# Optimization experiments

Measured on AMD Instinct MI355X. Metric: run time of the kernel, lower is better.

Reference implementation:

```python
"""Hybrid decoder trunk: DEPTH post-norm (DeepNorm) layers, each a macaron sandwich
  x <- LN(alpha*x + 0.5*SwiGLU_1(x))
  x <- LN(alpha*x + HybridMixer(x))
  x <- LN(alpha*x + 0.5*SwiGLU_2(x))
HybridMixer: one combined input projection whose columns are partitioned into two
parallel head groups reading the same normalised input:
  group A: causal sliding-window (128) grouped-query softmax attention with rotary
           positions and learned per-head attention sinks, evaluated on banded blocks;
  group B: multi-scale retention (per-head exponential decay, RetNet rotation),
           chunkwise-recurrent form, per-head GroupNorm and swish output gate.
Head-group outputs are concatenated and mapped by one output projection.
Input  x: (BATCH, SEQ, D_MODEL) float32.  Output: (BATCH, SEQ, D_MODEL).
"""
import jax, jax.numpy as jnp
from jax import lax

D_MODEL = 1024
BATCH = 8
SEQ = 4096
DEPTH = 4

HEAD_DIM = 64
ATTN_Q_HEADS = D_MODEL // (2 * HEAD_DIM)
ATTN_KV_HEADS = max(1, ATTN_Q_HEADS // 4)
RET_HEADS = D_MODEL // (2 * HEAD_DIM)
ATTN_WIDTH = ATTN_Q_HEADS * HEAD_DIM
KV_WIDTH = ATTN_KV_HEADS * HEAD_DIM
RET_WIDTH = RET_HEADS * HEAD_DIM
MIX_WIDTH = ATTN_WIDTH + RET_WIDTH
IN_SPLITS = (ATTN_WIDTH,
             ATTN_WIDTH + KV_WIDTH,
             ATTN_WIDTH + 2 * KV_WIDTH,
             ATTN_WIDTH + 2 * KV_WIDTH + RET_WIDTH,
             ATTN_WIDTH + 2 * KV_WIDTH + 2 * RET_WIDTH,
             ATTN_WIDTH + 2 * KV_WIDTH + 3 * RET_WIDTH)
IN_WIDTH = ATTN_WIDTH + 2 * KV_WIDTH + 4 * RET_WIDTH
WINDOW = 128
ATTN_BLOCK = 128
RET_CHUNK = 128
ROPE_THETA = 10000.0
RET_THETA = 10000.0
D_FF = ((8 * D_MODEL // 3 + 127) // 128) * 128
LN_EPS = 1e-5
GN_EPS = 1e-6
DEEPNORM_ALPHA = (2 * DEPTH) ** 0.25
DEEPNORM_BETA = (8 * DEPTH) ** -0.25


def layer_norm(x, g, b):
    xf = x.astype(jnp.float32)
    mu = jnp.mean(xf, axis=-1, keepdims=True)
    var = jnp.mean(jnp.square(xf - mu), axis=-1, keepdims=True)
    return ((xf - mu) * lax.rsqrt(var + LN_EPS)).astype(x.dtype) * g + b


def swiglu_ffn(x, w_gu, w_down):
    a, u = jnp.split(x @ w_gu, 2, axis=-1)
    return (jax.nn.silu(a) * u) @ w_down


def rope_tables(seq):
    pos = jnp.arange(seq, dtype=jnp.float32)
    inv_freq = ROPE_THETA ** (-jnp.arange(0, HEAD_DIM, 2, dtype=jnp.float32) / HEAD_DIM)
    ang = pos[:, None] * inv_freq[None, :]
    return jnp.cos(ang), jnp.sin(ang)


def retention_rotation_tables(seq):
    pos = jnp.arange(seq, dtype=jnp.float32)
    ang_freq = 1.0 / (RET_THETA ** jnp.linspace(0.0, 1.0, HEAD_DIM // 2, dtype=jnp.float32))
    ang = pos[:, None] * ang_freq[None, :]
    return jnp.cos(ang), jnp.sin(ang)


def apply_rope(x, cos, sin):
    c = cos[:, None, :].astype(x.dtype)
    s = sin[:, None, :].astype(x.dtype)
    x1, x2 = jnp.split(x, 2, axis=-1)
    return jnp.concatenate([x1 * c - x2 * s, x2 * c + x1 * s], axis=-1)


def apply_pair_rotation(x, cos, sin):
    c = cos[:, None, :].astype(x.dtype)
    s = sin[:, None, :].astype(x.dtype)
    xe = x[..., 0::2]
    xo = x[..., 1::2]
    return jnp.stack([xe * c - xo * s, xo * c + xe * s], axis=-1).reshape(x.shape)


def sliding_window_sink_attention(q, k, v, sinks):
    B, S, Hq, D = q.shape
    Hkv = k.shape[2]
    G = Hq // Hkv
    C = ATTN_BLOCK
    N = S // C
    qb = (q * (HEAD_DIM ** -0.5)).reshape(B, N, C, Hkv, G, D)

    def with_prev_block(t):
        tb = t.reshape(B, N, C, Hkv, D)
        prev = jnp.pad(tb, ((0, 0), (1, 0), (0, 0), (0, 0), (0, 0)))[:, :-1]
        return jnp.concatenate([prev, tb], axis=2)

    kk = with_prev_block(k)
    vv = with_prev_block(v)
    s = jnp.einsum('bnqhgd,bnkhd->bnhgqk', qb, kk).astype(jnp.float32)
    q_idx = jnp.arange(C)[:, None]
    k_rel = jnp.arange(2 * C)[None, :] - C
    rel = q_idx - k_rel
    band = (rel >= 0) & (rel < WINDOW)
    valid = (jnp.arange(N)[:, None] * C + k_rel) >= 0
    mask = band[None, :, :] & valid[:, None, :]
    s = jnp.where(mask[None, :, None, None, :, :], s, -jnp.inf)
    sink = sinks.astype(jnp.float32).reshape(Hkv, G)[None, None, :, :, None, None]
    m = jnp.maximum(jnp.max(s, axis=-1, keepdims=True), sink)
    p = jnp.exp(s - m)
    denom = jnp.sum(p, axis=-1, keepdims=True) + jnp.exp(sink - m)
    o = jnp.einsum('bnhgqk,bnkhd->bnqhgd', (p / denom).astype(v.dtype), vv)
    return o.reshape(B, S, Hq * D)


def multiscale_retention(q, k, v, gate):
    B, S, H, D = q.shape
    C = RET_CHUNK
    N = S // C
    log_gamma = jnp.log1p(-jnp.exp2(-5.0 - jnp.arange(H, dtype=jnp.float32)))
    idx = jnp.arange(C, dtype=jnp.float32)
    diff = idx[:, None] - idx[None, :]
    decay = jnp.where(diff[None] >= 0,
                      jnp.exp(jnp.maximum(diff, 0.0)[None] * log_gamma[:, None, None]), 0.0)
    w_k = jnp.exp((C - 1.0 - idx)[None, :] * log_gamma[:, None])
    w_q = jnp.exp((idx + 1.0)[None, :] * log_gamma[:, None])
    g_chunk = jnp.exp(C * log_gamma)
    qc = q.reshape(B, N, C, H, D)
    kc = k.reshape(B, N, C, H, D)
    vc = v.reshape(B, N, C, H, D)
    scores = jnp.einsum('bnihd,bnjhd->bnhij', qc, kc) * decay
    intra = jnp.einsum('bnhij,bnjhe->bnihe', scores, vc)
    kv = jnp.einsum('bnjhd,hj,bnjhe->bnhde', kc, w_k, vc)

    def step(state, kv_n):
        return state * g_chunk[None, :, None, None] + kv_n, state

    init = jnp.zeros((B, H, D, D), dtype=kv.dtype)
    _, states = lax.scan(step, init, jnp.moveaxis(kv, 1, 0))
    states = jnp.moveaxis(states, 0, 1)
    cross = jnp.einsum('bnihd,hi,bnhde->bnihe', qc, w_q, states)
    o = (intra + cross).reshape(B, S, H, D).astype(jnp.float32)
    mu = jnp.mean(o, axis=-1, keepdims=True)
    var = jnp.mean(jnp.square(o - mu), axis=-1, keepdims=True)
    o = ((o - mu) * lax.rsqrt(var + GN_EPS)).reshape(B, S, H * D).astype(gate.dtype)
    return jax.nn.silu(gate) * o


def hybrid_mixer(x, w_in, w_out, sinks, rope_cos, rope_sin, ret_cos, ret_sin):
    B, S, _ = x.shape
    h = x @ w_in
    qa, ka, va, qr, kr, vr, gr = jnp.split(h, IN_SPLITS, axis=-1)
    qa = apply_rope(qa.reshape(B, S, ATTN_Q_HEADS, HEAD_DIM), rope_cos, rope_sin)
    ka = apply_rope(ka.reshape(B, S, ATTN_KV_HEADS, HEAD_DIM), rope_cos, rope_sin)
    va = va.reshape(B, S, ATTN_KV_HEADS, HEAD_DIM)
    y_attn = sliding_window_sink_attention(qa, ka, va, sinks)
    qr = apply_pair_rotation(qr.reshape(B, S, RET_HEADS, HEAD_DIM), ret_cos, ret_sin)
    kr = apply_pair_rotation(kr.reshape(B, S, RET_HEADS, HEAD_DIM), ret_cos, ret_sin) * (HEAD_DIM ** -0.5)
    y_ret = multiscale_retention(qr, kr, vr.reshape(B, S, RET_HEADS, HEAD_DIM), gr)
    return jnp.concatenate([y_attn, y_ret], axis=-1) @ w_out


def setup_inputs(seed: int = 0) -> dict:
    key = jax.random.key(seed)
    ks = jax.random.split(key, 16)
    f32 = jnp.float32
    x = jax.random.normal(ks[0], (BATCH, SEQ, D_MODEL), f32)
    col_scale = jnp.concatenate([
        jnp.ones((ATTN_WIDTH + KV_WIDTH,), f32),
        jnp.full((KV_WIDTH,), DEEPNORM_BETA, f32),
        jnp.ones((2 * RET_WIDTH,), f32),
        jnp.full((RET_WIDTH,), DEEPNORM_BETA, f32),
        jnp.ones((RET_WIDTH,), f32)])
    w_in = jax.random.normal(ks[1], (DEPTH, D_MODEL, IN_WIDTH), f32) * (D_MODEL ** -0.5) * col_scale
    w_out = jax.random.normal(ks[2], (DEPTH, MIX_WIDTH, D_MODEL), f32) * (MIX_WIDTH ** -0.5) * DEEPNORM_BETA
    attn_sinks = 0.5 * jax.random.normal(ks[3], (DEPTH, ATTN_Q_HEADS), f32)
    ffn1_w_gu = jax.random.normal(ks[4], (DEPTH, D_MODEL, 2 * D_FF), f32) * (D_MODEL ** -0.5) * DEEPNORM_BETA
    ffn1_w_down = jax.random.normal(ks[5], (DEPTH, D_FF, D_MODEL), f32) * (D_FF ** -0.5) * DEEPNORM_BETA
    ffn2_w_gu = jax.random.normal(ks[6], (DEPTH, D_MODEL, 2 * D_FF), f32) * (D_MODEL ** -0.5) * DEEPNORM_BETA
    ffn2_w_down = jax.random.normal(ks[7], (DEPTH, D_FF, D_MODEL), f32) * (D_FF ** -0.5) * DEEPNORM_BETA
    ln1_g = 1.0 + 0.02 * jax.random.normal(ks[8], (DEPTH, D_MODEL), f32)
    ln1_b = 0.02 * jax.random.normal(ks[9], (DEPTH, D_MODEL), f32)
    ln2_g = 1.0 + 0.02 * jax.random.normal(ks[10], (DEPTH, D_MODEL), f32)
    ln2_b = 0.02 * jax.random.normal(ks[11], (DEPTH, D_MODEL), f32)
    ln3_g = 1.0 + 0.02 * jax.random.normal(ks[12], (DEPTH, D_MODEL), f32)
    ln3_b = 0.02 * jax.random.normal(ks[13], (DEPTH, D_MODEL), f32)
    return {"x": x, "w_in": w_in, "w_out": w_out, "attn_sinks": attn_sinks,
            "ffn1_w_gu": ffn1_w_gu, "ffn1_w_down": ffn1_w_down,
            "ffn2_w_gu": ffn2_w_gu, "ffn2_w_down": ffn2_w_down,
            "ln1_g": ln1_g, "ln1_b": ln1_b, "ln2_g": ln2_g, "ln2_b": ln2_b,
            "ln3_g": ln3_g, "ln3_b": ln3_b}


def reference(x, w_in, w_out, attn_sinks, ffn1_w_gu, ffn1_w_down, ffn2_w_gu, ffn2_w_down,
              ln1_g, ln1_b, ln2_g, ln2_b, ln3_g, ln3_b):
    S = x.shape[1]
    rope_cos, rope_sin = rope_tables(S)
    ret_cos, ret_sin = retention_rotation_tables(S)
    for l in range(DEPTH):
        x = layer_norm(DEEPNORM_ALPHA * x + 0.5 * swiglu_ffn(x, ffn1_w_gu[l], ffn1_w_down[l]),
                       ln1_g[l], ln1_b[l])
        x = layer_norm(DEEPNORM_ALPHA * x + hybrid_mixer(x, w_in[l], w_out[l], attn_sinks[l],
                                                         rope_cos, rope_sin, ret_cos, ret_sin),
                       ln2_g[l], ln2_b[l])
        x = layer_norm(DEEPNORM_ALPHA * x + 0.5 * swiglu_ffn(x, ffn2_w_gu[l], ffn2_w_down[l]),
                       ln3_g[l], ln3_b[l])
    return x
```

## Files before the change

### kernel.hip

```cpp
#include <hip/hip_runtime.h>
#include <hip/hip_cooperative_groups.h>
#include <cstdio>
#include <cstdint>
namespace cg = cooperative_groups;
#ifndef MK_ONE_LAUNCH
#define MK_ONE_LAUNCH 1
#endif
namespace pg8 {
#define PG8_LAS __attribute__((address_space(3)))
typedef unsigned short bf16_t;
typedef short bf16x8 __attribute__((ext_vector_type(8)));
typedef float f32x4 __attribute__((ext_vector_type(4)));
typedef unsigned u32x4 __attribute__((ext_vector_type(4)));
constexpr int BM = 256, BK = 64, HALF = 128, HTB = HALF * BK * 2  , STAGE_BYTES = 8 * HTB, NXCD = 8, WGM = 8;

__host__ __device__ __forceinline__ int lds_byte(int r, int c) { const int st = (r >> 4) * 2 + (c >> 5), rr = r & 15, cc = c & 31, ob = rr * 64 + cc * 2; return st * 1024 + (ob ^ (((ob >> 9) & 1) << 5)); }
__host__ __device__ __forceinline__ void stage_rc(int b, int& R, int& C) { const int st = b / 1024, sb = b % 1024, swz = sb ^ (((sb >> 9) & 1) << 5); R = (st >> 1) * 16 + swz / 64; C = (st & 1) * 32 + (swz % 64) / 2; }
__host__ __device__ __forceinline__ int perm32(int rho) { const int n = rho >> 4, i = rho & 15; return 8 * (i >> 2) + 4 * n + (i & 3); }

struct Unit { int pm, pn; };
struct Gemm { const bf16_t* A; const bf16_t* Bt; int M, N, K; };

struct StaticOrder {
    int nM, nN, nwg, G, c;
// ... 129 lines not shown
            PG8_WAIT_V(6); PG8_BAR; PG8_MMA(1, 1, At, B1); PG8_BAR;
            PG8_LDB(B0, 1, 0); PG8_SCHED; PG8_LDA(At, 1, 0); PG8_STAGE(PG8_SA(0, 1), a2 + hstep, voffA);
            PG8_WAIT_L(8); PG8_BAR; PG8_WAIT_L(0); PG8_MMA(0, 0, At, B0); PG8_BAR; PG8_SCHED;
            PG8_LDB(B1, 1, 1); PG8_STAGE(PG8_SB(1, 0), b3, voffB);
            PG8_BAR; PG8_WAIT_L(0); PG8_MMA(0, 1, At, B1); PG8_BAR;
            PG8_LDA(At, 1, 1); PG8_STAGE(PG8_SA(1, 0), a3, voffA);
            PG8_BAR; PG8_WAIT_L(0); PG8_MMA(1, 0, At, B0); PG8_BAR; PG8_SCHED;
            PG8_STAGE(PG8_SB(1, 1), b3 + hstep, voffB);
            PG8_WAIT_V(6); PG8_BAR; PG8_MMA(1, 1, At, B1); PG8_BAR;
            }
        }
        if constexpr (ALIGN_EPI) { if (wr == 0) PG8_BAR; }
        if constexpr (!Epi::AFTER_DRAIN) { int t2_ = threadIdx.x; asm volatile("" : "+v"(t2_)); E(acc, cur, wr, wc, t2_ & 15, (t2_ & 63) >> 4); S.done(cur); }
        if (!has_next) break;
#pragma unroll
        for (int a = 0; a < 2; ++a)
#pragma unroll
            for (int b = 0; b < 2; ++b)
#pragma unroll
                for (int m = 0; m < 4; ++m)
#pragma unroll
                    for (int n = 0; n < 2; ++n) acc[a][b][m][n] = (f32x4){0.f, 0.f, 0.f, 0.f};
        cur = nxt; cA = nA; cB = nB; ++ui;
        if constexpr (ALIGN_EPI) { if (wr == 1) PG8_BAR; }
    }
    PG8_WAIT_V(0);
    if constexpr (!ALIGN_EPI) { if (wr == 0) PG8_BAR; }
    PG8_BAR;
    if constexpr (Epi::AFTER_DRAIN) { E.fused(acc, cur, wr, wc, fr, fq, lds, wid, lane); S.done(cur); }
#undef PG8_SA
#undef PG8_SB
#undef PG8_STAGE
#undef PG8_LDA
#undef PG8_LDB
#undef PG8_MMA
#undef PG8_WAIT_V
#undef PG8_WAIT_L
#undef PG8_BAR
#undef PG8_SCHED
}
}

#define DI __device__ __forceinline__
#define LAS __attribute__((address_space(3)))
typedef unsigned short bf16;
typedef short bf16x8 __attribute__((ext_vector_type(8)));
typedef short s16x4 __attribute__((ext_vector_type(4)));
typedef float f32x4 __attribute__((ext_vector_type(4)));
typedef float f32x2 __attribute__((ext_vector_type(2)));
typedef float f32x16 __attribute__((ext_vector_type(16)));
typedef unsigned u32x4 __attribute__((ext_vector_type(4)));
typedef unsigned u32x2 __attribute__((ext_vector_type(2)));
typedef __bf16 bf16x2_t __attribute__((ext_vector_type(2)));
typedef LAS unsigned char lds_u8;

constexpr int NWAVES = 8, NTHREADS = 512;
constexpr int BATCH = 8, SEQ = 4096, D = 1024, DEPTH = 4, M = BATCH * SEQ;
constexpr int HD = 64, FF = 2816, INW = 2816, GUW = 2 * FF;
constexpr float ALPHA = 1.681792830507429f;
constexpr float LN_EPS = 1e-5f, GN_EPS = 1e-6f;
constexpr float LOG2E = 1.4426950408889634f;
constexpr float QSCALE = 0.125f * LOG2E;

constexpr size_t MiB = 1u << 20;
constexpr size_t WS_TAB = 1 * MiB;
constexpr size_t WS_WGU1 = 4 * MiB, WS_WD1 = 16 * MiB, WS_WGU2 = 22 * MiB, WS_WD2 = 34 * MiB, WS_WIN = 40 * MiB, WS_WOUT = 46 * MiB;
constexpr size_t WS_XB = 48 * MiB;
constexpr size_t WS_HB = 112 * MiB;
constexpr size_t WS_YM = 288 * MiB;
constexpr size_t WS_END = 352 * MiB;
constexpr int LDS_BYTES = 147456;

DI unsigned cvtpk(float lo, float hi) { f32x2 v = {lo, hi}; bf16x2_t b = __builtin_convertvector(v, bf16x2_t); return __builtin_bit_cast(unsigned, b); }
DI float bf2f(unsigned short b) { return __uint_as_float((unsigned)b << 16); }
DI float fast_exp2(float x) { return __builtin_amdgcn_exp2f(x); }
DI float fast_rcp(float x) { return __builtin_amdgcn_rcpf(x); }
DI unsigned pk4_fp8(float a, float b, float c, float d) {
    a = fminf(fmaxf(a, -448.f), 448.f); b = fminf(fmaxf(b, -448.f), 448.f); c = fminf(fmaxf(c, -448.f), 448.f); d = fminf(fmaxf(d, -448.f), 448.f);
    int v = __builtin_amdgcn_cvt_pk_fp8_f32(a, b, 0, false); v = __builtin_amdgcn_cvt_pk_fp8_f32(c, d, v, true); return (unsigned)v;
}
constexpr float WGU_SCALE = 64.f, WD_SCALE = 128.f, H_SCALE = 8.f;
DI float q8(float v) {
    const float a = fabsf(v);
    if (a >= 448.f) return copysignf(448.f, v);
    if (a < 0.015625f) return rintf(v * 512.f) * (1.f / 512.f);
    unsigned u = __float_as_uint(v); u += 0x7FFFFu + ((u >> 20) & 1u); u &= 0xFFF00000u; return __uint_as_float(u);
}
#ifdef EMU_FP8
#define Q8S(v, s) (q8((v) * (s)) * (1.0f / (s)))
#else
#define Q8S(v, s) (v)
#endif
DI float silu_f(float a) { return a * fast_rcp(1.0f + fast_exp2(-a * LOG2E)); }
DI float shx(float v, int mask, int lane) { return __builtin_bit_cast(float, __builtin_amdgcn_ds_bpermute(((lane ^ mask) & 63) << 2, __builtin_bit_cast(int, v))); }
DI float wave_sum(float v, int lane) {
#pragma unroll
    for (int o = 1; o < 64; o <<= 1) v += shx(v, o, lane);
    return v;
}
DI int opaque_tid() { int t = threadIdx.x; asm volatile("" : "+v"(t)); return t; }
DI int crow(int r, int hi) { return (r & 3) + 8 * (r >> 2) + 4 * hi; }
#define MFMA32(a, b, c) __builtin_amdgcn_mfma_f32_32x32x16_bf16((a), (b), (c), 0, 0, 0)

namespace pg8 {
struct EpiSwiGLU {
    static constexpr bool PERM = true, AFTER_DRAIN = false;
    bf16_t* H;
    __device__ __forceinline__ void operator()(const f32x4 (&acc)[2][2][4][2], const Unit& u, int wr, int wc, int fr, int fq) const {
        const int row0 = u.pm * BM + wr * 64 + fr, col0 = u.pn * 128 + wc * 32 + 8 * fq;
#pragma unroll
        for (int ai = 0; ai < 2; ++ai)
#pragma unroll
            for (int m = 0; m < 4; ++m) {
                bf16_t* rowp = H + (size_t)(row0 + ai * HALF + m * 16) * FF + col0;
                float h[8];
#pragma unroll
                for (int n = 0; n < 2; ++n)
#pragma unroll
                    for (int j = 0; j < 4; ++j) h[n * 4 + j] = Q8S(silu_f(acc[ai][0][m][n][j]) * acc[ai][1][m][n][j], 8.0f);
                u32x4 w; w.x = cvtpk(h[0], h[1]); w.y = cvtpk(h[2], h[3]); w.z = cvtpk(h[4], h[5]); w.w = cvtpk(h[6], h[7]);
                *(u32x4*)rowp = w;
            }
    }
};
struct EpiSwiGLU8 {
    static constexpr bool PERM = true, AFTER_DRAIN = false;
    unsigned char* H;
    __device__ __forceinline__ void operator()(const f32x4 (&acc)[2][2][4][2], const Unit& u, int wr, int wc, int fr, int fq) const {
        const int row0 = u.pm * BM + wr * 64 + fr, col0 = u.pn * 128 + wc * 32 + 8 * fq;
        const float is = 1.0f / WGU_SCALE;
#pragma unroll
        for (int ai = 0; ai < 2; ++ai)
#pragma unroll
            for (int m = 0; m < 4; ++m) {
                unsigned char* rowp = H + (size_t)(row0 + ai * HALF + m * 16) * FF + col0;
                float h[8];
#pragma unroll
                for (int n = 0; n < 2; ++n)
#pragma unroll
                    for (int j = 0; j < 4; ++j) h[n * 4 + j] = silu_f(acc[ai][0][m][n][j] * is) * (acc[ai][1][m][n][j] * (is * H_SCALE));
                u32x2 w; w.x = pk4_fp8(h[0], h[1], h[2], h[3]); w.y = pk4_fp8(h[4], h[5], h[6], h[7]);
                *(u32x2*)rowp = w;
            }
    }
};
struct EpiResid {
    static constexpr bool PERM = false, AFTER_DRAIN = false;
    const float* X; float* Y; float s;
    __device__ __forceinline__ void operator()(const f32x4 (&acc)[2][2][4][2], const Unit& u, int wr, int wc, int fr, int fq) const {
        const int col0 = u.pn * BM + wc * 32 + 4 * fq;
#pragma unroll
        for (int ai = 0; ai < 2; ++ai)
#pragma unroll
            for (int m = 0; m < 4; ++m) {
                const size_t off = (size_t)(u.pm * BM + ai * HALF + wr * 64 + m * 16 + fr) * D + col0;
#pragma unroll
                for (int bj = 0; bj < 2; ++bj)
#pragma unroll
                    for (int n = 0; n < 2; ++n) {
                        const f32x4 xv = *(const f32x4*)(X + off + bj * HALF + n * 16);
                        *(f32x4*)(Y + off + bj * HALF + n * 16) = xv * ALPHA + acc[ai][bj][m][n] * s;
                    }
            }
    }
};
struct EpiInProj {
    static constexpr bool PERM = true, AFTER_DRAIN = false;
    bf16_t* O; const float* tab;
    __device__ __forceinline__ void operator()(const f32x4 (&acc)[2][2][4][2], const Unit& u, int wr, int wc, int fr, int fq) const {
        const int pn = u.pn;
        int mode;
        float sc = 1.f;
        if (pn < 2) { mode = 1; sc = QSCALE; } else if (pn == 2) { mode = (wc < 2) ? 1 : 0; } else if (pn < 5) { mode = 2; } else if (pn < 7) { mode = 2; sc = 0.125f; } else if (pn < 9) { mode = 0; } else { mode = 3; }
        const int row0 = u.pm * BM + wr * 64 + fr, col0 = pn * 256 + wc * 64 + 8 * fq;
        const float* rc = tab; const float* rs = tab + SEQ * 32; const float* tc = tab + 2 * SEQ * 32; const float* ts = tab + 3 * SEQ * 32;
#pragma unroll
        for (int ai = 0; ai < 2; ++ai)
#pragma unroll
            for (int m = 0; m < 4; ++m) {
                const int row = row0 + ai * HALF + m * 16, pos = row & (SEQ - 1);
                bf16_t* rowp = O + (size_t)row * INW + col0;
                float o[2][8];
                if (mode == 1) {
#pragma unroll
                    for (int n = 0; n < 2; ++n) {
                        const f32x4 c = *(const f32x4*)(rc + pos * 32 + 8 * fq + 4 * n), s = *(const f32x4*)(rs + pos * 32 + 8 * fq + 4 * n);
#pragma unroll
                        for (int j = 0; j < 4; ++j) { const float x1 = acc[ai][0][m][n][j], x2 = acc[ai][1][m][n][j];
                            o[0][n * 4 + j] = (x1 * c[j] - x2 * s[j]) * sc; o[1][n * 4 + j] = (x2 * c[j] + x1 * s[j]) * sc; }
                    }
                } else if (mode == 2) {
#pragma unroll
                    for (int bj = 0; bj < 2; ++bj)
#pragma unroll
                        for (int n = 0; n < 2; ++n) {
                            const f32x2 c = *(const f32x2*)(tc + pos * 32 + bj * 16 + 4 * fq + 2 * n), s = *(const f32x2*)(ts + pos * 32 + bj * 16 + 4 * fq + 2 * n);
#pragma unroll
                            for (int p = 0; p < 2; ++p) { const float xe = acc[ai][bj][m][n][2 * p], xo = acc[ai][bj][m][n][2 * p + 1];
                                o[bj][n * 4 + 2 * p] = (xe * c[p] - xo * s[p]) * sc; o[bj][n * 4 + 2 * p + 1] = (xo * c[p] + xe * s[p]) * sc; }
                        }
                } else {
#pragma unroll
                    for (int bj = 0; bj < 2; ++bj)
#pragma unroll
                        for (int n = 0; n < 2; ++n)
#pragma unroll
                            for (int j = 0; j < 4; ++j) { const float v = acc[ai][bj][m][n][j]; o[bj][n * 4 + j] = (mode == 3) ? silu_f(v) : v; }
                }
#pragma unroll
                for (int bj = 0; bj < 2; ++bj) {
                    u32x4 w; w.x = cvtpk(o[bj][0], o[bj][1]); w.y = cvtpk(o[bj][2], o[bj][3]); w.z = cvtpk(o[bj][4], o[bj][5]); w.w = cvtpk(o[bj][6], o[bj][7]);
                    *(u32x4*)(rowp + bj * 32) = w;
                }
            }
    }
};
// ... 13 lines not shown
    const int c = lane & 7;
#pragma unroll
    for (int j = 0; j < 4; ++j) { const int n = (lane >> 3) + 8 * j; const LAS float* s = scr + (8 * c) * 33 + n;
        if (f8s == 0.f) {
            u32x4 o; o.x = cvtpk(s[0 * 33], s[1 * 33]); o.y = cvtpk(s[2 * 33], s[3 * 33]); o.z = cvtpk(s[4 * 33], s[5 * 33]); o.w = cvtpk(s[6 * 33], s[7 * 33]);
            *(u32x4*)((bf16*)WT + (size_t)(n0 + n) * K + k0 + 8 * c) = o;
        } else {
            u32x2 o; o.x = pk4_fp8(s[0 * 33] * f8s, s[1 * 33] * f8s, s[2 * 33] * f8s, s[3 * 33] * f8s); o.y = pk4_fp8(s[4 * 33] * f8s, s[5 * 33] * f8s, s[6 * 33] * f8s, s[7 * 33] * f8s);
            *(u32x2*)((unsigned char*)WT + (size_t)(n0 + n) * K + k0 + 8 * c) = o;
        } }
    asm volatile("s_waitcnt lgkmcnt(0)" ::: "memory");
}
DI int src_col(int which, int n0) {
    if (which == 0) { const int pn = n0 >> 8, c = n0 & 255; return (c >> 7) * FF + pn * 128 + (c & 127); }
    if (which == 2) { const int pn = n0 >> 8, c = n0 & 255; return pn * 256 + ((c & 127) >> 5) * 64 + (c >> 7) * 32 + (c & 31); }
    return n0;
}
DI void convert_matrix_items(const float* W, int K, int N, int which, void* WT, LAS float* scr, int lane, int first, int gw, int NGW) {
    const int nblk = N / 32, nitems = (K / 64) * nblk;
    int it = gw - (first % NGW); if (it < 0) it += NGW;
    for (; it < nitems; it += NGW) { const int kb = it / nblk, nb = it % nblk; transpose_item(W, K, N, src_col(which, nb * 32), WT, nb * 32, kb * 64, scr, lane, which == 0 ? WGU_SCALE : (which == 3 ? WD_SCALE : 0.f)); }
}
typedef const Args __attribute__((address_space(4))) CArgs;
DI void convert_layer_weights(const CArgs& a, int l, unsigned char* ws, LAS unsigned char* lds, int wave, int lane, int gw, int NGW) {
    LAS float* scr = (LAS float*)(lds + wave * 16384);
    constexpr int I_GU = (D / 64) * (GUW / 32), I_D = (FF / 64) * (D / 32), I_IN = (D / 64) * (INW / 32), I_OUT = (D / 64) * (D / 32);
    int first = 0;
    convert_matrix_items(a.w_gu1 + (size_t)l * D * GUW, D, GUW, 0, (bf16*)(ws + WS_WGU1), scr, lane, first, gw, NGW); first += I_GU;
    convert_matrix_items(a.w_d1 + (size_t)l * FF * D, FF, D, 3, (bf16*)(ws + WS_WD1), scr, lane, first, gw, NGW); first += I_D;
    convert_matrix_items(a.w_in + (size_t)l * D * INW, D, INW, 2, (bf16*)(ws + WS_WIN), scr, lane, first, gw, NGW); first += I_IN;
    convert_matrix_items(a.w_out + (size_t)l * D * D, D, D, 1, (bf16*)(ws + WS_WOUT), scr, lane, first, gw, NGW); first += I_OUT;
    convert_matrix_items(a.w_gu2 + (size_t)l * D * GUW, D, GUW, 0, (bf16*)(ws + WS_WGU2), scr, lane, first, gw, NGW); first += I_GU;
    convert_matrix_items(a.w_d2 + (size_t)l * FF * D, FF, D, 3, (bf16*)(ws + WS_WD2), scr, lane, first, gw, NGW);
}
DI void sincos_d(double x, float& c, float& s) {
    const double TWO_PI = 6.283185307179586476925;
    const double k = __builtin_rint(x / TWO_PI), r = x - k * TWO_PI, r2 = r * r;
    double sn = r, cs = 1.0, tsn = r, tcs = 1.0;
#pragma unroll 1
    for (int i = 1; i <= 15; ++i) { tcs *= -r2 / (double)((2 * i - 1) * (2 * i)); cs += tcs; tsn *= -r2 / (double)((2 * i) * (2 * i + 1)); sn += tsn; }
    c = (float)cs; s = (float)sn;
}
DI void build_tables(float* tab, int gtid, int nthreads) {
    for (int e = gtid; e < 2 * SEQ * 32; e += nthreads) {
        const int which = e / (SEQ * 32), r = e % (SEQ * 32), pos = r >> 5, i = r & 31;
        const double base = which == 0 ? 0.7498942093324558 : 0.7429639507594947;
        double f = 1.0;
#pragma unroll 1
        for (int k = 0; k < i; ++k) f *= base;
        float c, s; sincos_d((double)pos * f, c, s);
        tab[(size_t)(2 * which) * SEQ * 32 + r] = c; tab[(size_t)(2 * which + 1) * SEQ * 32 + r] = s;
    }
}
DI void row_to_fp8(const float* xrow, unsigned char* orow, int lane) {
    const f32x4* xr = (const f32x4*)xrow + lane; unsigned* o4 = (unsigned*)orow + lane;
#pragma unroll
    for (int j = 0; j < 4; ++j) { const f32x4 v = xr[64 * j]; o4[64 * j] = pk4_fp8(v[0], v[1], v[2], v[3]); }
}
DI void ln_row(const float* yrow, float* xrow, bf16* brow, const float* g, const float* b, int lane, bool quant) {
    const f32x4* yr = (const f32x4*)yrow + lane;
    f32x4 v[4]; float s = 0.f;
#pragma unroll
    for (int j = 0; j < 4; ++j) { v[j] = yr[64 * j]; s += (v[j][0] + v[j][1]) + (v[j][2] + v[j][3]); }
    const float mean = wave_sum(s, lane) * (1.f / D); float s2 = 0.f;
#pragma unroll
    for (int j = 0; j < 4; ++j) { v[j] = v[j] - mean; s2 += (v[j][0] * v[j][0] + v[j][1] * v[j][1]) + (v[j][2] * v[j][2] + v[j][3] * v[j][3]); }
    const float rstd = 1.f / sqrtf(wave_sum(s2, lane) * (1.f / D) + LN_EPS);
    f32x4* xo = (f32x4*)xrow + lane; u32x2* bo = (u32x2*)brow + lane;
#pragma unroll
    for (int j = 0; j < 4; ++j) {
        const f32x4 gg = ((const f32x4*)g)[lane + 64 * j], bb = ((const f32x4*)b)[lane + 64 * j];
        const f32x4 o = v[j] * rstd * gg + bb; xo[64 * j] = o;
        if (quant) { ((unsigned*)brow)[lane + 64 * j] = pk4_fp8(o[0], o[1], o[2], o[3]); }
        else { u32x2 w; w.x = cvtpk(o[0], o[1]); w.y = cvtpk(o[2], o[3]); bo[64 * j] = w; }
    }
}

constexpr int A_KS = 0, A_KSTR = 72 * 2;
constexpr int A_VT = 256 * A_KSTR, A_VSTR = 264 * 2;
constexpr int A_STG = A_VT + 64 * A_VSTR, STG_STR = 72 * 2, STG_BYTES = 32 * STG_STR;
static_assert(A_STG + 8 * STG_BYTES <= 131072, "attention LDS");

DI void stage_out_store(lds_u8* stg, const f32x16 (&o)[2], int r32, int hi) {
#pragma unroll
    for (int db = 0; db < 2; ++db)
#pragma unroll
        for (int rg = 0; rg < 4; ++rg) {
            u32x2 w; w.x = cvtpk(o[db][4 * rg], o[db][4 * rg + 1]); w.y = cvtpk(o[db][4 * rg + 2], o[db][4 * rg + 3]);
            *(LAS u32x2*)(stg + r32 * STG_STR + (db * 32 + 8 * rg + 4 * hi) * 2) = w;
        }
}

DI void attn_unit(lds_u8* lds, const bf16* HM, bf16* YM, const float* sinks, int b, int g, int n) {
    const int tid = opaque_tid(), lane = tid & 63, r32 = lane & 31, hi = lane >> 5, wid = __builtin_amdgcn_readfirstlane(tid >> 6);
    const long keyrow0 = (long)b * SEQ + n * 128 - 128;
    {
        const int token = tid & 255; const bool valid = (n > 0) || (token >= 128);
        const bf16* src = HM + (keyrow0 + token) * INW + 512 + g * 64;
#pragma unroll
        for (int i = 0; i < 4; ++i) {
            const int dc = (tid >> 8) + 2 * i;
            u32x4 kv = {0u, 0u, 0u, 0u}, vv = {0u, 0u, 0u, 0u};
            if (valid) { kv = *(const u32x4*)(src + dc * 8); vv = *(const u32x4*)(src + 128 + dc * 8); }
            *(LAS u32x4*)(lds + A_KS + token * A_KSTR + dc * 16) = kv;
            const bf16x8 v8 = __builtin_bit_cast(bf16x8, vv);
#pragma unroll
            for (int ii = 0; ii < 8; ++ii) *(LAS short*)(lds + A_VT + (dc * 8 + ii) * A_VSTR + token * 2) = v8[ii];
        }
    }
    __syncthreads();
    const int hq = g * 4 + (wid >> 1);
    const float sink2 = sinks[hq] * LOG2E;
    lds_u8* stg = lds + A_STG + wid * STG_BYTES;
    const int jmin = (n == 0) ? 128 : 0;
#pragma unroll 1
    for (int qb = 0; qb < 2; ++qb) {
        const int i0 = (wid & 1) * 64 + qb * 32, iq = i0 + r32;
        const long qrow = (long)b * SEQ + n * 128 + iq;
        bf16x8 qf[4];
#pragma unroll
        for (int ks = 0; ks < 4; ++ks) qf[ks] = *(const bf16x8*)(HM + qrow * INW + hq * 64 + ks * 16 + hi * 8);
        float mrun = sink2, lrun = (hi == 0) ? 1.f : 0.f;
        f32x16 o[2];
#pragma unroll
        for (int r = 0; r < 16; ++r) { o[0][r] = 0.f; o[1][r] = 0.f; }
#pragma unroll 1
        for (int t = 0; t < 5; ++t) {
// ... 234 lines not shown
        unsigned nloc = b.st[0], nx = b.st[1];
        if (nloc == 0u) { xcd_barrier_complete(bar, b.x, nloc, nx); b.st[0] = nloc; b.st[1] = nx; }
        const unsigned old = xb_add(&bar[XB_XSUB(b.x)], 1u);
        const unsigned gen = old / nloc;
        if (old + 1u == (gen + 1u) * nloc) {
            __builtin_amdgcn_fence(__ATOMIC_RELEASE, "agent");
            asm volatile("s_waitcnt vmcnt(0)" ::: "memory");
            const unsigned og = xb_add(&bar[XB_TOP], 1u);
            const unsigned tg = og / nx;
            if (og + 1u == (tg + 1u) * nx) xb_add(&bar[XB_TOPGEN], 1u);
            else XB_SPIN(xb_ld(&bar[XB_TOPGEN]) == tg, bar);
            __builtin_amdgcn_fence(__ATOMIC_ACQUIRE, "agent");
            xb_add(&bar[XB_XGEN(b.x)], 1u);
            asm volatile("s_waitcnt vmcnt(0)" ::: "memory");
        } else {
            XB_SPIN(xb_ld(&bar[XB_XGEN(b.x)]) == gen, bar);
            __builtin_amdgcn_fence(__ATOMIC_ACQUIRE, "agent");
            asm volatile("s_waitcnt vmcnt(0)" ::: "memory");
        }
    }
    __syncthreads();
}
#ifdef SKIP_RET
#define RET_UNIT(bb, hh, ss)
#else
#define RET_UNIT(bb, hh, ss) ret_unit(lds, HB, YM, (bb), (hh), (ss))
#endif
#ifdef SKIP_ATT
#define ATT_UNIT(bb, gg, nn)
#else
#define ATT_UNIT(bb, gg, nn) attn_unit(lds, HB, YM, a.sinks + l * 8, (bb), (gg), (nn))
#endif
__global__ void __launch_bounds__(NTHREADS, 2) mk_fwd(Args a_) {
    extern __shared__ __attribute__((aligned(16))) unsigned char lds_raw[];
    {
        volatile LAS unsigned* MISC0 = (volatile LAS unsigned*)((LAS unsigned char*)lds_raw + 131072 + 320);
        if (opaque_tid() < 64) MISC0[opaque_tid()] = 0u;
        __syncthreads();
    }
    bool bar_ready = false;
    const int ph_lo = a_.ph_lo, ph_hi = a_.ph_hi;
#pragma unroll 1
    for (int ph = ph_lo; ph < ph_hi; ++ph) {
        int z_ = 0; asm volatile("" : "+s"(z_));
        const CArgs* ap_ = (const CArgs*)__builtin_amdgcn_kernarg_segment_ptr(); asm volatile("" : "+s"(ap_)); const CArgs& a = *ap_;
        LAS unsigned char* lds = (LAS unsigned char*)lds_raw + z_;
        const int G = gridDim.x + z_, bx = blockIdx.x + z_;
        const int vcu = (G % 8 == 0) ? (bx % 8) * (G / 8) + bx / 8 : bx;
        const int NGW = G * NWAVES;
        unsigned char* ws = a.ws + z_;
        float* tab = (float*)(ws + WS_TAB);
        bf16* XB = (bf16*)(ws + WS_XB); bf16* HB = (bf16*)(ws + WS_HB); bf16* YM = (bf16*)(ws + WS_YM);
        float* X = a.out + z_;
        if (ph == 0) {
            const int tid = opaque_tid(), lane = tid & 63, wave = __builtin_amdgcn_readfirstlane(tid >> 6), gw = vcu * NWAVES + wave;
            if (bx == 0) for (int i = tid; i < XCD_BAR_WORDS; i += NTHREADS) ((unsigned*)ws)[i] = 0u;
            build_tables(tab, vcu * NTHREADS + tid, G * NTHREADS);
            convert_layer_weights(a, 0, ws, lds, wave, lane, gw, NGW);
            for (int m = gw; m < M; m += NGW) row_to_fp8(a.x + (size_t)m * D, (unsigned char*)XB + (size_t)m * D, lane);
        } else {
            const int l = (ph - 1) / 10, s = (ph - 1) % 10;
            if (s == 0 || s == 7) {
                pg8::Gemm g{XB, (const bf16*)(ws + (s == 0 ? WS_WGU1 : WS_WGU2)), M, GUW, D / 2}; pg8::StaticOrder S; S.init(M, GUW, G, bx);
                pg8::EpiSwiGLU8 E{(unsigned char*)HB};
                pg8::gemm_phase<pg8::EpiSwiGLU8, pg8::StaticOrder, true, true, true>(lds, g, S, E);
            } else if (s == 1 || s == 8) {
                pg8::Gemm g{HB, (const bf16*)(ws + (s == 1 ? WS_WD1 : WS_WD2)), M, D, FF / 2}; pg8::StaticOrder S; S.init(M, D, G, bx);
                pg8::EpiResid E{(l == 0 && s == 1) ? a.x : X, X, 0.5f / (WD_SCALE * H_SCALE)};
                pg8::gemm_phase<pg8::EpiResid, pg8::StaticOrder, true, true, true>(lds, g, S, E);
            } else if (s == 5) {
                pg8::Gemm g{YM, (const bf16*)(ws + WS_WOUT), M, D, D}; pg8::StaticOrder S; S.init(M, D, G, bx);
                pg8::EpiResid E{X, X, 1.0f};
                pg8::gemm_phase<pg8::EpiResid, pg8::StaticOrder, true, true, false>(lds, g, S, E);
            } else if (s == 3) {
                pg8::Gemm g{XB, (const bf16*)(ws + WS_WIN), M, INW, D}; pg8::StaticOrder S; S.init(M, INW, G, bx);
                pg8::EpiInProj E{HB, tab};
                pg8::gemm_phase<pg8::EpiInProj, pg8::StaticOrder, true, true, false>(lds, g, S, E);
            } else if (s == 4) {
                if (G == 256) {
                    const int seg = vcu & 3, a0 = (vcu >> 2) * 8 + (seg == 0 ? 0 : (seg == 1 ? 3 : (seg == 2 ? 5 : 7))), an = (seg == 0 ? 3 : (seg == 3 ? 1 : 2));
                    RET_UNIT(vcu >> 5, (vcu >> 2) & 7, seg);
                    for (int u = a0; u < a0 + an; ++u) { ATT_UNIT(u >> 6, (u >> 5) & 1, u & 31); }
                } else {
                    for (int u = vcu; u < 256; u += G) { RET_UNIT(u >> 5, (u >> 2) & 7, u & 3); }
                    for (int u = vcu; u < BATCH * 2 * 32; u += G) { ATT_UNIT(u >> 6, (u >> 5) & 1, u & 31); }
                }
            } else {
                const int tid = opaque_tid(), lane = tid & 63, wave = __builtin_amdgcn_readfirstlane(tid >> 6), gw = vcu * NWAVES + wave;
                const int k = (s == 2) ? 0 : (s == 6 ? 1 : 2);
                const float* gp = (k == 0 ? a.ln_g0 : (k == 1 ? a.ln_g1 : a.ln_g2)) + l * D; const float* bp = (k == 0 ? a.ln_b0 : (k == 1 ? a.ln_b1 : a.ln_b2)) + l * D;
                for (int m = gw; m < M; m += NGW) ln_row(X + (size_t)m * D, X + (size_t)m * D, (s != 2) ? (bf16*)((unsigned char*)XB + (size_t)m * D) : XB + (size_t)m * D, gp, bp, lane, s != 2);
                if (s == 9 && l + 1 < DEPTH) convert_layer_weights(a, l + 1, ws, lds, wave, lane, gw, NGW);
            }
        }
        if (ph + 1 < ph_hi) {
            unsigned* bw_ = (unsigned*)ws; volatile LAS unsigned* st_ = (volatile LAS unsigned*)(lds + 131072 + 320) + 8;
            if (!bar_ready) { __syncthreads(); cg::this_grid().sync(); (void)xcd_barrier_post(bw_, st_); bar_ready = true; }
            else { XcdBarrier bar; bar.bar = bw_; bar.x = xb_xcc_id(); bar.st = st_; xcd_barrier(bar); }
        }
    }
}

extern "C" void kernel_launch(void* const* d_in, const int* in_sizes, int n_in, void* d_out, int out_size, void* d_ws, size_t ws_size, hipStream_t stream) {
    static int grid = 0;
    if (grid == 0) {
        if (n_in != 14 || in_sizes[0] != M * D || out_size != M * D || ws_size < WS_END) { fprintf(stderr, "kernel_launch: unexpected shapes: n_in %d in0 %d out %d ws %zu\n", n_in, n_in > 0 ? in_sizes[0] : -1, out_size, ws_size); grid = -1; return; }
        int dev = 0, cus = 0, per_cu = 0;
        if (hipGetDevice(&dev) != hipSuccess || hipDeviceGetAttribute(&cus, hipDeviceAttributeMultiprocessorCount, dev) != hipSuccess) { grid = -1; return; }
        if (hipFuncSetAttribute((const void*)mk_fwd, hipFuncAttributeMaxDynamicSharedMemorySize, LDS_BYTES) != hipSuccess) { fprintf(stderr, "kernel_launch: hipFuncSetAttribute failed\n"); grid = -1; return; }
        if (hipOccupancyMaxActiveBlocksPerMultiprocessor(&per_cu, (const void*)mk_fwd, NTHREADS, LDS_BYTES) != hipSuccess || per_cu < 1) { fprintf(stderr, "kernel_launch: occupancy query gave %d\n", per_cu); per_cu = 1; }
        (void)hipGetLastError();
        grid = cus * per_cu;
        fprintf(stderr, "kernel_launch: grid %d (cus %d x %d)\n", grid, cus, per_cu);
    }
    if (grid < 0) return;
    Args a{};
    a.x = (const float*)d_in[0]; a.w_in = (const float*)d_in[1]; a.w_out = (const float*)d_in[2]; a.sinks = (const float*)d_in[3];
    a.w_gu1 = (const float*)d_in[4]; a.w_d1 = (const float*)d_in[5]; a.w_gu2 = (const float*)d_in[6]; a.w_d2 = (const float*)d_in[7];
    a.ln_g0 = (const float*)d_in[8]; a.ln_b0 = (const float*)d_in[9]; a.ln_g1 = (const float*)d_in[10]; a.ln_b1 = (const float*)d_in[11];
    a.ln_g2 = (const float*)d_in[12]; a.ln_b2 = (const float*)d_in[13];
    a.out = (float*)d_out; a.ws = (unsigned char*)d_ws;
    constexpr int NPH = 1 + 10 * DEPTH;
#if MK_ONE_LAUNCH
    a.ph_lo = 0; a.ph_hi = NPH;
    void* params[] = {&a};
    hipError_t e = hipLaunchCooperativeKernel((const void*)mk_fwd, dim3(grid), dim3(NTHREADS), params, LDS_BYTES, stream);
    if (e != hipSuccess) fprintf(stderr, "kernel_launch: cooperative launch failed: %s (grid %d)\n", hipGetErrorString(e), grid);
#else
    for (int p = 0; p < NPH; ++p) { a.ph_lo = p; a.ph_hi = p + 1; hipLaunchKernelGGL(mk_fwd, dim3(grid), dim3(NTHREADS), LDS_BYTES, stream, a); }
#endif
}
```

Baseline: 5.258 ms.

## Store pre-norm residual in fp16 and fold LayerNorm apply into GEMM epilogue

The residual stream between sublayers is now stored as fp16 pre-normalisation values plus per-row mean/rstd stats, not as fp32 normalised rows. The down-projection and output-projection epilogues apply the previous LayerNorm on the fly (x-mean)*rstd*g+b, add the scaled GEMM result and write fp16 back. LN phases read the fp16 buffer, process four rows per wave with batched shuffle reductions, write only the stats and the quantised GEMM input, and write fp32 only for the final output. This roughly halves residual read/write traffic and removes an fp32 round trip per sublayer, at the cost of fp16 precision in the residual stream and extra workspace.

```diff
diff --git a/kernel.hip b/kernel.hip
--- a/kernel.hip
+++ b/kernel.hip
@@ -205,6 +205,8 @@
 typedef unsigned u32x4 __attribute__((ext_vector_type(4)));
 typedef unsigned u32x2 __attribute__((ext_vector_type(2)));
 typedef __bf16 bf16x2_t __attribute__((ext_vector_type(2)));
+typedef _Float16 f16x4 __attribute__((ext_vector_type(4)));
+typedef _Float16 f16x8 __attribute__((ext_vector_type(8)));
 typedef LAS unsigned char lds_u8;
 
 constexpr int NWAVES = 8, NTHREADS = 512;
@@ -216,12 +218,15 @@
 constexpr float QSCALE = 0.125f * LOG2E;
 
 constexpr size_t MiB = 1u << 20;
+constexpr size_t WS_STAT0 = 3 * MiB + 256 * 1024, WS_ONES = 3 * MiB + 512 * 1024;
+constexpr size_t WS_STAT = 3 * MiB;
 constexpr size_t WS_TAB = 1 * MiB;
 constexpr size_t WS_WGU1 = 4 * MiB, WS_WD1 = 16 * MiB, WS_WGU2 = 22 * MiB, WS_WD2 = 34 * MiB, WS_WIN = 40 * MiB, WS_WOUT = 46 * MiB;
 constexpr size_t WS_XB = 48 * MiB;
 constexpr size_t WS_HB = 112 * MiB;
 constexpr size_t WS_YM = 288 * MiB;
-constexpr size_t WS_END = 352 * MiB;
+constexpr size_t WS_Y = 352 * MiB;
+constexpr size_t WS_END = 416 * MiB;
 constexpr int LDS_BYTES = 147456;
 
 DI unsigned cvtpk(float lo, float hi) { f32x2 v = {lo, hi}; bf16x2_t b = __builtin_convertvector(v, bf16x2_t); return __builtin_bit_cast(unsigned, b); }
@@ -298,23 +303,36 @@
     }
 };
 struct EpiResid {
-    static constexpr bool PERM = false, AFTER_DRAIN = false;
-    const float* X; float* Y; float s;
+    static constexpr bool PERM = true, AFTER_DRAIN = false;
+    _Float16* Y; float s; const f32x2* stats; const float* g; const float* b;
     __device__ __forceinline__ void operator()(const f32x4 (&acc)[2][2][4][2], const Unit& u, int wr, int wc, int fr, int fq) const {
-        const int col0 = u.pn * BM + wc * 32 + 4 * fq;
+        const int col0 = u.pn * BM + wc * 32 + 8 * fq, row0 = u.pm * BM + wr * 64 + fr;
+        f32x2 st[2][4];
 #pragma unroll
         for (int ai = 0; ai < 2; ++ai)
 #pragma unroll
-            for (int m = 0; m < 4; ++m) {
-                const size_t off = (size_t)(u.pm * BM + ai * HALF + wr * 64 + m * 16 + fr) * D + col0;
-#pragma unroll
-                for (int bj = 0; bj < 2; ++bj)
+            for (int m = 0; m < 4; ++m) st[ai][m] = stats[row0 + ai * HALF + m * 16];
+#pragma unroll
+        for (int bj = 0; bj < 2; ++bj) {
+            f32x4 ga[2], ab[2];
+#pragma unroll
+            for (int n = 0; n < 2; ++n) { ga[n] = *(const f32x4*)(g + col0 + bj * HALF + 4 * n) * ALPHA; ab[n] = *(const f32x4*)(b + col0 + bj * HALF + 4 * n) * ALPHA; }
+#pragma unroll
+            for (int ai = 0; ai < 2; ++ai)
+#pragma unroll
+                for (int m = 0; m < 4; ++m) {
+                    _Float16* p = Y + (size_t)(row0 + ai * HALF + m * 16) * D + col0 + bj * HALF;
+                    const f16x8 xh = *(const f16x8*)p;
+                    f16x8 oh;
 #pragma unroll
                     for (int n = 0; n < 2; ++n) {
-                        const f32x4 xv = *(const f32x4*)(X + off + bj * HALF + n * 16);
-                        *(f32x4*)(Y + off + bj * HALF + n * 16) = xv * ALPHA + acc[ai][bj][m][n] * s;
+                        const f32x4 xv = {(float)xh[4 * n], (float)xh[4 * n + 1], (float)xh[4 * n + 2], (float)xh[4 * n + 3]};
+                        const f32x4 y = (xv - st[ai][m].x) * (ga[n] * st[ai][m].y) + (ab[n] + acc[ai][bj][m][n] * s);
+                        oh[4 * n] = (_Float16)y[0]; oh[4 * n + 1] = (_Float16)y[1]; oh[4 * n + 2] = (_Float16)y[2]; oh[4 * n + 3] = (_Float16)y[3];
                     }
-            }
+                    *(f16x8*)p = oh;
+                }
+        }
     }
 };
 struct EpiInProj {
@@ -434,27 +452,53 @@
         tab[(size_t)(2 * which) * SEQ * 32 + r] = c; tab[(size_t)(2 * which + 1) * SEQ * 32 + r] = s;
     }
 }
-DI void row_to_fp8(const float* xrow, unsigned char* orow, int lane) {
-    const f32x4* xr = (const f32x4*)xrow + lane; unsigned* o4 = (unsigned*)orow + lane;
-#pragma unroll
-    for (int j = 0; j < 4; ++j) { const f32x4 v = xr[64 * j]; o4[64 * j] = pk4_fp8(v[0], v[1], v[2], v[3]); }
-}
-DI void ln_row(const float* yrow, float* xrow, bf16* brow, const float* g, const float* b, int lane, bool quant) {
-    const f32x4* yr = (const f32x4*)yrow + lane;
-    f32x4 v[4]; float s = 0.f;
-#pragma unroll
-    for (int j = 0; j < 4; ++j) { v[j] = yr[64 * j]; s += (v[j][0] + v[j][1]) + (v[j][2] + v[j][3]); }
-    const float mean = wave_sum(s, lane) * (1.f / D); float s2 = 0.f;
-#pragma unroll
-    for (int j = 0; j < 4; ++j) { v[j] = v[j] - mean; s2 += (v[j][0] * v[j][0] + v[j][1] * v[j][1]) + (v[j][2] * v[j][2] + v[j][3] * v[j][3]); }
-    const float rstd = 1.f / sqrtf(wave_sum(s2, lane) * (1.f / D) + LN_EPS);
-    f32x4* xo = (f32x4*)xrow + lane; u32x2* bo = (u32x2*)brow + lane;
-#pragma unroll
-    for (int j = 0; j < 4; ++j) {
-        const f32x4 gg = ((const f32x4*)g)[lane + 64 * j], bb = ((const f32x4*)b)[lane + 64 * j];
-        const f32x4 o = v[j] * rstd * gg + bb; xo[64 * j] = o;
-        if (quant) { ((unsigned*)brow)[lane + 64 * j] = pk4_fp8(o[0], o[1], o[2], o[3]); }
-        else { u32x2 w; w.x = cvtpk(o[0], o[1]); w.y = cvtpk(o[2], o[3]); bo[64 * j] = w; }
+DI void row_to_fp8_f16(const float* xrow, unsigned char* orow, _Float16* hrow, int lane) {
+    const f32x4* xr = (const f32x4*)xrow + lane; unsigned* o4 = (unsigned*)orow + lane; f16x4* h4 = (f16x4*)hrow + lane;
+#pragma unroll
+    for (int j = 0; j < 4; ++j) { const f32x4 v = xr[64 * j]; o4[64 * j] = pk4_fp8(v[0], v[1], v[2], v[3]); h4[64 * j] = (f16x4){(_Float16)v[0], (_Float16)v[1], (_Float16)v[2], (_Float16)v[3]}; }
+}
+template <int NR> DI void ln_rows(const _Float16* Y, float* Xo, void* XBv, f32x2* stat, const float* g, const float* b, int lane, bool quant, bool write_x, int m0, int mstep) {
+    f32x4 v[NR][4]; float s[NR], s2[NR];
+    {   f16x8 h[NR][2];
+#pragma unroll
+        for (int r = 0; r < NR; ++r) { const f16x8* yr = (const f16x8*)(Y + (size_t)(m0 + r * mstep) * D) + lane; h[r][0] = yr[0]; h[r][1] = yr[64]; }
+#pragma unroll
+        for (int r = 0; r < NR; ++r)
+#pragma unroll
+            for (int c = 0; c < 2; ++c)
+#pragma unroll
+                for (int q = 0; q < 2; ++q) v[r][2 * c + q] = (f32x4){(float)h[r][c][4 * q], (float)h[r][c][4 * q + 1], (float)h[r][c][4 * q + 2], (float)h[r][c][4 * q + 3]};
+    }
+#pragma unroll
+    for (int r = 0; r < NR; ++r) { s[r] = 0.f;
+#pragma unroll
+        for (int j = 0; j < 4; ++j) s[r] += (v[r][j][0] + v[r][j][1]) + (v[r][j][2] + v[r][j][3]); }
+#pragma unroll
+    for (int o = 1; o < 64; o <<= 1)
+#pragma unroll
+        for (int r = 0; r < NR; ++r) s[r] += shx(s[r], o, lane);
+#pragma unroll
+    for (int r = 0; r < NR; ++r) { const float mean = s[r] * (1.f / D); s[r] = mean; s2[r] = 0.f;
+#pragma unroll
+        for (int j = 0; j < 4; ++j) { v[r][j] = v[r][j] - mean; s2[r] += (v[r][j][0] * v[r][j][0] + v[r][j][1] * v[r][j][1]) + (v[r][j][2] * v[r][j][2] + v[r][j][3] * v[r][j][3]); } }
+#pragma unroll
+    for (int o = 1; o < 64; o <<= 1)
+#pragma unroll
+        for (int r = 0; r < NR; ++r) s2[r] += shx(s2[r], o, lane);
+#pragma unroll
+    for (int c = 0; c < 2; ++c) {
+        const int e0 = c * 512 + 8 * lane;
+        const f32x4 g0 = *(const f32x4*)(g + e0), g1 = *(const f32x4*)(g + e0 + 4), b0 = *(const f32x4*)(b + e0), b1 = *(const f32x4*)(b + e0 + 4);
+#pragma unroll
+        for (int r = 0; r < NR; ++r) {
+            const int m = m0 + r * mstep;
+            const float rstd = 1.f / sqrtf(s2[r] * (1.f / D) + LN_EPS);
+            if (c == 0 && lane == 0) stat[m] = (f32x2){s[r], rstd};
+            const f32x4 o0 = v[r][2 * c] * rstd * g0 + b0, o1 = v[r][2 * c + 1] * rstd * g1 + b1;
+            if (write_x) { float* xo = Xo + (size_t)m * D + e0; *(f32x4*)xo = o0; *(f32x4*)(xo + 4) = o1; }
+            if (quant) { u32x2 w; w.x = pk4_fp8(o0[0], o0[1], o0[2], o0[3]); w.y = pk4_fp8(o1[0], o1[1], o1[2], o1[3]); *(u32x2*)((unsigned char*)XBv + (size_t)m * D + e0) = w; }
+            else { u32x4 w; w.x = cvtpk(o0[0], o0[1]); w.y = cvtpk(o0[2], o0[3]); w.z = cvtpk(o1[0], o1[1]); w.w = cvtpk(o1[2], o1[3]); *(u32x4*)((bf16*)XBv + (size_t)m * D + e0) = w; }
+        }
     }
 }
 
@@ -795,25 +839,35 @@
         float* tab = (float*)(ws + WS_TAB);
         bf16* XB = (bf16*)(ws + WS_XB); bf16* HB = (bf16*)(ws + WS_HB); bf16* YM = (bf16*)(ws + WS_YM);
         float* X = a.out + z_;
+        _Float16* YH = (_Float16*)(ws + WS_Y);
         if (ph == 0) {
             const int tid = opaque_tid(), lane = tid & 63, wave = __builtin_amdgcn_readfirstlane(tid >> 6), gw = vcu * NWAVES + wave;
             if (bx == 0) for (int i = tid; i < XCD_BAR_WORDS; i += NTHREADS) ((unsigned*)ws)[i] = 0u;
             build_tables(tab, vcu * NTHREADS + tid, G * NTHREADS);
+            for (int i = vcu * NTHREADS + tid; i < M; i += G * NTHREADS) ((f32x2*)(ws + WS_STAT0))[i] = (f32x2){__int_as_float(z_), __int_as_float(0x3f800000 + z_)};
+            for (int i = vcu * NTHREADS + tid; i < 2 * D; i += G * NTHREADS) ((float*)(ws + WS_ONES))[i] = (i < D) ? __int_as_float(0x3f800000 + z_) : __int_as_float(z_);
             convert_layer_weights(a, 0, ws, lds, wave, lane, gw, NGW);
-            for (int m = gw; m < M; m += NGW) row_to_fp8(a.x + (size_t)m * D, (unsigned char*)XB + (size_t)m * D, lane);
+            for (int m = gw; m < M; m += NGW) row_to_fp8_f16(a.x + (size_t)m * D, (unsigned char*)XB + (size_t)m * D, YH + (size_t)m * D, lane);
         } else {
+#ifdef PROBE_DUP
+            const int l = (ph - 1) / 11, q_ = (ph - 1) % 11, s = (q_ <= PROBE_DUP) ? q_ : q_ - 1;
+#else
             const int l = (ph - 1) / 10, s = (ph - 1) % 10;
+#endif
             if (s == 0 || s == 7) {
                 pg8::Gemm g{XB, (const bf16*)(ws + (s == 0 ? WS_WGU1 : WS_WGU2)), M, GUW, D / 2}; pg8::StaticOrder S; S.init(M, GUW, G, bx);
                 pg8::EpiSwiGLU8 E{(unsigned char*)HB};
                 pg8::gemm_phase<pg8::EpiSwiGLU8, pg8::StaticOrder, true, true, true>(lds, g, S, E);
             } else if (s == 1 || s == 8) {
                 pg8::Gemm g{HB, (const bf16*)(ws + (s == 1 ? WS_WD1 : WS_WD2)), M, D, FF / 2}; pg8::StaticOrder S; S.init(M, D, G, bx);
-                pg8::EpiResid E{(l == 0 && s == 1) ? a.x : X, X, 0.5f / (WD_SCALE * H_SCALE)};
+                const bool raw = (l == 0 && s == 1);
+                const float* xg = raw ? (const float*)(ws + WS_ONES) : (s == 1 ? a.ln_g2 + (l - 1) * D : a.ln_g1 + l * D);
+                const float* xb = raw ? (const float*)(ws + WS_ONES) + D : (s == 1 ? a.ln_b2 + (l - 1) * D : a.ln_b1 + l * D);
+                pg8::EpiResid E{YH, 0.5f / (WD_SCALE * H_SCALE), (const f32x2*)(ws + (raw ? WS_STAT0 : WS_STAT)), xg, xb};
                 pg8::gemm_phase<pg8::EpiResid, pg8::StaticOrder, true, true, true>(lds, g, S, E);
             } else if (s == 5) {
                 pg8::Gemm g{YM, (const bf16*)(ws + WS_WOUT), M, D, D}; pg8::StaticOrder S; S.init(M, D, G, bx);
-                pg8::EpiResid E{X, X, 1.0f};
+                pg8::EpiResid E{YH, 1.0f, (const f32x2*)(ws + WS_STAT), a.ln_g0 + l * D, a.ln_b0 + l * D};
                 pg8::gemm_phase<pg8::EpiResid, pg8::StaticOrder, true, true, false>(lds, g, S, E);
             } else if (s == 3) {
                 pg8::Gemm g{XB, (const bf16*)(ws + WS_WIN), M, INW, D}; pg8::StaticOrder S; S.init(M, INW, G, bx);
@@ -832,7 +886,9 @@
                 const int tid = opaque_tid(), lane = tid & 63, wave = __builtin_amdgcn_readfirstlane(tid >> 6), gw = vcu * NWAVES + wave;
                 const int k = (s == 2) ? 0 : (s == 6 ? 1 : 2);
                 const float* gp = (k == 0 ? a.ln_g0 : (k == 1 ? a.ln_g1 : a.ln_g2)) + l * D; const float* bp = (k == 0 ? a.ln_b0 : (k == 1 ? a.ln_b1 : a.ln_b2)) + l * D;
-                for (int m = gw; m < M; m += NGW) ln_row(X + (size_t)m * D, X + (size_t)m * D, (s != 2) ? (bf16*)((unsigned char*)XB + (size_t)m * D) : XB + (size_t)m * D, gp, bp, lane, s != 2);
+                const bool fin = (s == 9 && l + 1 == DEPTH);
+                if (M % (4 * NGW) == 0) { for (int m = gw; m < M; m += 4 * NGW) ln_rows<4>(YH, X, XB, (f32x2*)(ws + WS_STAT), gp, bp, lane, s != 2, fin, m, NGW); }
+                else { for (int m = gw; m < M; m += NGW) ln_rows<1>(YH, X, XB, (f32x2*)(ws + WS_STAT), gp, bp, lane, s != 2, fin, m, NGW); }
                 if (s == 9 && l + 1 < DEPTH) convert_layer_weights(a, l + 1, ws, lds, wave, lane, gw, NGW);
             }
         }
@@ -863,7 +919,11 @@
     a.ln_g0 = (const float*)d_in[8]; a.ln_b0 = (const float*)d_in[9]; a.ln_g1 = (const float*)d_in[10]; a.ln_b1 = (const float*)d_in[11];
     a.ln_g2 = (const float*)d_in[12]; a.ln_b2 = (const float*)d_in[13];
     a.out = (float*)d_out; a.ws = (unsigned char*)d_ws;
+#ifdef PROBE_DUP
+    constexpr int NPH = 1 + 11 * DEPTH;
+#else
     constexpr int NPH = 1 + 10 * DEPTH;
+#endif
 #if MK_ONE_LAUNCH
     a.ph_lo = 0; a.ph_hi = NPH;
     void* params[] = {&a};
```

Measured after the change: 4.632 ms. -11.9%, faster.
